# Kernel optimization log

Measured on AMD Instinct MI355X. Metric: run time of the kernel, lower is better.

The kernel has to match this reference:

```python
"""Two-layer interleaved hybrid decoder trunk.

Layer i uses token mixer (i mod 2): even layers use multi-head latent attention
(low-rank compressed KV plus a decoupled rotary key, DeepSeek-V3 style). Odd
layers use stick-breaking attention (sigmoid break probabilities, no softmax, no
positional encoding, strictly causal). Both mixers are swept in 128-query blocks.
Every layer then runs a pre-norm 4-head cross-attention into a fixed set of 256
memory tokens, followed by a pre-norm squared-ReLU MLP. All sub-layers use
RMSNorm pre-normalisation and plain residual adds, and one final RMSNorm is
applied at the end.

Inputs:
  x         (BATCH, SEQ, D_MODEL) float32
  mem       (BATCH, 256, D_MODEL) float32
  positions (BATCH, SEQ) int32, absolute positions used by the rotary key of MLA
  learned parameters, stacked over the layers that use them
Output:
  (BATCH, SEQ, D_MODEL)
"""
import jax, jax.numpy as jnp
from jax import lax

D_MODEL = 1024
BATCH = 8
SEQ = 2048
DEPTH = 2

N_MIXERS = 2
N_MLA_LAYERS = (DEPTH + 1) // 2
N_SB_LAYERS = DEPTH // 2
BLOCK_Q = 128
EPS = 1e-6
MLA_HEADS = 8
MLA_Q_LORA = 384
MLA_KV_LORA = 256
MLA_NOPE = 128
MLA_ROPE = 64
MLA_V = 128
ROPE_THETA = 10000.0
POS_OFFSET_MAX = 4096
SB_HEADS = 8
SB_HEAD_DIM = D_MODEL // SB_HEADS
MEM_LEN = 256
MEM_HEADS = 4
MEM_HEAD_DIM = 128
D_FF = 4 * D_MODEL


NEG_BIG = -1e30


def rmsnorm(x, g):
    xf = x.astype(jnp.float32)
    y = xf * lax.rsqrt(jnp.mean(xf * xf, axis=-1, keepdims=True) + EPS)
    return (y * g.astype(jnp.float32)).astype(x.dtype)


def rope_tables(positions):
    inv_freq = ROPE_THETA ** (-jnp.arange(0, MLA_ROPE, 2, dtype=jnp.float32) / MLA_ROPE)
    ang = positions.astype(jnp.float32)[..., None] * inv_freq
    return jnp.cos(ang)[:, :, None, :], jnp.sin(ang)[:, :, None, :]


def apply_rope(x, cos, sin):
    half = x.shape[-1] // 2
    x1, x2 = x[..., :half], x[..., half:]
    c = cos.astype(x.dtype)
    s = sin.astype(x.dtype)
    return jnp.concatenate([x1 * c - x2 * s, x1 * s + x2 * c], axis=-1)


def blocked_causal_softmax_attn(q, k, v, scale):
    S = q.shape[1]
    outs = []
    for i in range(S // BLOCK_Q):
        lo, hi = i * BLOCK_Q, (i + 1) * BLOCK_Q
        s = jnp.einsum('bqhd,bkhd->bhqk', q[:, lo:hi], k[:, :hi]).astype(jnp.float32) * scale
        causal = (lo + jnp.arange(BLOCK_Q))[:, None] >= jnp.arange(hi)[None, :]
        p = jax.nn.softmax(jnp.where(causal, s, NEG_BIG), axis=-1).astype(v.dtype)
        outs.append(jnp.einsum('bhqk,bkhd->bqhd', p, v[:, :hi]))
    return jnp.concatenate(outs, axis=1)


def mla_mixer(h, cos, sin, w_dkv, g_q, g_kv, w_uq, w_ukv, w_o):
    B, S, _ = h.shape
    lat = h @ w_dkv
    c_q = rmsnorm(lat[..., :MLA_Q_LORA], g_q)
    c_kv = rmsnorm(lat[..., MLA_Q_LORA:MLA_Q_LORA + MLA_KV_LORA], g_kv)
    k_pe = lat[..., MLA_Q_LORA + MLA_KV_LORA:][:, :, None, :]
    q = (c_q @ w_uq).reshape(B, S, MLA_HEADS, MLA_NOPE + MLA_ROPE)
    kv = (c_kv @ w_ukv).reshape(B, S, MLA_HEADS, MLA_NOPE + MLA_V)
    q_pe = apply_rope(q[..., MLA_NOPE:], cos, sin)
    k_pe = apply_rope(k_pe, cos, sin)
    q = jnp.concatenate([q[..., :MLA_NOPE], q_pe], axis=-1)
    k = jnp.concatenate([kv[..., :MLA_NOPE],
                         jnp.broadcast_to(k_pe, (B, S, MLA_HEADS, MLA_ROPE))], axis=-1)
    v = kv[..., MLA_NOPE:]
    o = blocked_causal_softmax_attn(q, k, v, (MLA_NOPE + MLA_ROPE) ** -0.5)
    return o.reshape(B, S, MLA_HEADS * MLA_V) @ w_o


def stick_breaking_mixer(h, w_qkv, w_o):
    B, S, _ = h.shape
    qkv = (h @ w_qkv).reshape(B, S, 3, SB_HEADS, SB_HEAD_DIM)
    q, k, v = qkv[:, :, 0], qkv[:, :, 1], qkv[:, :, 2]
    scale = SB_HEAD_DIM ** -0.5
    outs = []
    for i in range(S // BLOCK_Q):
        lo, hi = i * BLOCK_Q, (i + 1) * BLOCK_Q
        z = jnp.einsum('bqhd,bkhd->bhqk', q[:, lo:hi], k[:, :hi]).astype(jnp.float32) * scale
        strict = jnp.arange(hi)[None, :] < (lo + jnp.arange(BLOCK_Q))[:, None]
        log_fail = jnp.where(strict, -jax.nn.softplus(z), 0.0)
        excl = lax.cumsum(log_fail, axis=3, reverse=True) - log_fail
        a = jnp.where(strict, jnp.exp(jax.nn.log_sigmoid(z) + excl), 0.0)
        outs.append(jnp.einsum('bhqk,bkhd->bqhd', a.astype(v.dtype), v[:, :hi]))
    o = jnp.concatenate(outs, axis=1)
    return o.reshape(B, S, SB_HEADS * SB_HEAD_DIM) @ w_o


def mem_cross_attn(h, m, w_q, w_kv, w_o):
    B, S, _ = h.shape
    q = (h @ w_q).reshape(B, S, MEM_HEADS, MEM_HEAD_DIM)
    kv = (m @ w_kv).reshape(B, m.shape[1], 2, MEM_HEADS, MEM_HEAD_DIM)
    s = jnp.einsum('bqhd,bmhd->bhqm', q, kv[:, :, 0]).astype(jnp.float32) * MEM_HEAD_DIM ** -0.5
    p = jax.nn.softmax(s, axis=-1).astype(h.dtype)
    o = jnp.einsum('bhqm,bmhd->bqhd', p, kv[:, :, 1])
    return o.reshape(B, S, MEM_HEADS * MEM_HEAD_DIM) @ w_o


def sq_relu_mlp(h, w_in, w_out):
    return jnp.square(jax.nn.relu(h @ w_in)) @ w_out


def setup_inputs(seed: int = 0) -> dict:
    key = jax.random.key(seed)
    ks = iter(jax.random.split(key, 32))
    f32 = jnp.float32

    def w(shape, fan_in):
        return jax.random.normal(next(ks), shape, f32) * (fan_in ** -0.5)

    def gain(shape):
        return 1.0 + 0.02 * jax.random.normal(next(ks), shape, f32)

    x = jax.random.normal(next(ks), (BATCH, SEQ, D_MODEL), f32)
    mem = jax.random.normal(next(ks), (BATCH, MEM_LEN, D_MODEL), f32)
    offset = jax.random.randint(next(ks), (BATCH, 1), 0, POS_OFFSET_MAX, dtype=jnp.int32)
    positions = (offset + jnp.arange(SEQ, dtype=jnp.int32)[None, :]).astype(jnp.int32)
    return {
        "x": x,
        "mem": mem,
        "positions": positions,
        "norm_mix": gain((DEPTH, D_MODEL)),
        "norm_cross": gain((DEPTH, D_MODEL)),
        "norm_mem": gain((DEPTH, D_MODEL)),
        "norm_mlp": gain((DEPTH, D_MODEL)),
        "norm_final": gain((D_MODEL,)),
        "mla_w_dkv": w((N_MLA_LAYERS, D_MODEL, MLA_Q_LORA + MLA_KV_LORA + MLA_ROPE), D_MODEL),
        "mla_g_q": gain((N_MLA_LAYERS, MLA_Q_LORA)),
        "mla_g_kv": gain((N_MLA_LAYERS, MLA_KV_LORA)),
        "mla_w_uq": w((N_MLA_LAYERS, MLA_Q_LORA, MLA_HEADS * (MLA_NOPE + MLA_ROPE)), MLA_Q_LORA),
        "mla_w_ukv": w((N_MLA_LAYERS, MLA_KV_LORA, MLA_HEADS * (MLA_NOPE + MLA_V)), MLA_KV_LORA),
        "mla_w_o": w((N_MLA_LAYERS, MLA_HEADS * MLA_V, D_MODEL), MLA_HEADS * MLA_V),
        "sb_w_qkv": w((N_SB_LAYERS, D_MODEL, 3 * SB_HEADS * SB_HEAD_DIM), D_MODEL),
        "sb_w_o": w((N_SB_LAYERS, SB_HEADS * SB_HEAD_DIM, D_MODEL), SB_HEADS * SB_HEAD_DIM),
        "xa_w_q": w((DEPTH, D_MODEL, MEM_HEADS * MEM_HEAD_DIM), D_MODEL),
        "xa_w_kv": w((DEPTH, D_MODEL, 2 * MEM_HEADS * MEM_HEAD_DIM), D_MODEL),
        "xa_w_o": w((DEPTH, MEM_HEADS * MEM_HEAD_DIM, D_MODEL), MEM_HEADS * MEM_HEAD_DIM),
        "mlp_w_in": w((DEPTH, D_MODEL, D_FF), D_MODEL),
        "mlp_w_out": w((DEPTH, D_FF, D_MODEL), D_FF),
    }


def reference(x, mem, positions, norm_mix, norm_cross, norm_mem, norm_mlp, norm_final,
              mla_w_dkv, mla_g_q, mla_g_kv, mla_w_uq, mla_w_ukv, mla_w_o,
              sb_w_qkv, sb_w_o, xa_w_q, xa_w_kv, xa_w_o, mlp_w_in, mlp_w_out):
    cos, sin = rope_tables(positions)
    h = x
    for i in range(DEPTH):
        a = rmsnorm(h, norm_mix[i])
        j = i // N_MIXERS
        if i % N_MIXERS == 0:
            h = h + mla_mixer(a, cos, sin, mla_w_dkv[j], mla_g_q[j], mla_g_kv[j],
                              mla_w_uq[j], mla_w_ukv[j], mla_w_o[j])
        else:
            h = h + stick_breaking_mixer(a, sb_w_qkv[j], sb_w_o[j])
        h = h + mem_cross_attn(rmsnorm(h, norm_cross[i]), rmsnorm(mem, norm_mem[i]),
                               xa_w_q[i], xa_w_kv[i], xa_w_o[i])
        h = h + sq_relu_mlp(rmsnorm(h, norm_mlp[i]), mlp_w_in[i], mlp_w_out[i])
    return rmsnorm(h, norm_final)
```

## Files before the change

kernel.hip:

```cpp
#include <hip/hip_runtime.h>
#include <cstdio>
#include <cstdint>
namespace pg8 {
#define PG8_LAS __attribute__((address_space(3)))
typedef unsigned short bf16_t;
typedef short bf16x8 __attribute__((ext_vector_type(8)));
typedef float f32x4 __attribute__((ext_vector_type(4)));
typedef unsigned u32x4 __attribute__((ext_vector_type(4)));
constexpr int BM = 256, BK = 64, HALF = 128, HTB = HALF * BK * 2  , STAGE_BYTES = 8 * HTB, NXCD = 8, WGM = 8;

__host__ __device__ __forceinline__ int lds_byte(int r, int c) { const int st = (r >> 4) * 2 + (c >> 5), rr = r & 15, cc = c & 31, ob = rr * 64 + cc * 2; return st * 1024 + (ob ^ (((ob >> 9) & 1) << 5)); }
__host__ __device__ __forceinline__ void stage_rc(int b, int& R, int& C) { const int st = b / 1024, sb = b % 1024, swz = sb ^ (((sb >> 9) & 1) << 5); R = (st >> 1) * 16 + swz / 64; C = (st & 1) * 32 + (swz % 64) / 2; }
__host__ __device__ __forceinline__ int perm32(int rho) { const int n = rho >> 4, i = rho & 15; return 8 * (i >> 2) + 4 * n + (i & 3); }

struct Unit { int pm, pn; };
struct Gemm { const bf16_t* A; const bf16_t* Bt; int M, N, K, lda; };

struct StaticOrder {
    int nM, nN, nwg, G, c;
    __host__ __device__ void init(int M, int N, int G_, int c_) { nM = M / BM; nN = N / BM; nwg = nM * nN; G = G_; c = c_; }
    __host__ __device__ bool next(int i, Unit& u) const {
        const long L = (long)i * G + c; if (L >= nwg) return false;
        int wgid = (int)L; { const int q = nwg / NXCD, r = nwg % NXCD, xcd = wgid % NXCD, off = wgid / NXCD; wgid = (xcd < r ? xcd * (q + 1) : r * (q + 1) + (xcd - r) * q) + off; }
        const int nig = WGM * nN, gid = wgid / nig, fm = gid * WGM, gsz = (nM - fm) < WGM ? (nM - fm) : WGM;
        u.pm = fm + ((wgid % nig) % gsz); u.pn = (wgid % nig) / gsz; return true;
    }
};

__device__ __forceinline__ unsigned cvt_pk_bf16(float lo, float hi) { unsigned r; asm volatile("v_cvt_pk_bf16_f32 %0, %1, %2" : "=v"(r) : "v"(lo), "v"(hi)); return r; }

template <class F> struct EpiB {
    static constexpr bool PERM = true;
    F f;
    __device__ __forceinline__ void operator()(const f32x4 (&acc)[2][2][4][2], const Unit& u, int wr, int wc, int fr, int fq) const {
        const int row0 = u.pm * BM + wr * 64 + fr, col0 = u.pn * BM + wc * 32 + 8 * fq;
#pragma unroll
        for (int ai = 0; ai < 2; ++ai)
#pragma unroll
            for (int m = 0; m < 4; ++m) { const int row = row0 + ai * HALF + m * 16;
#pragma unroll
                for (int bj = 0; bj < 2; ++bj) f(row, col0 + bj * HALF, acc[ai][bj][m][0], acc[ai][bj][m][1]); }
    }
};
struct EpiRes {
    static constexpr bool PERM = false;
    const float* base; float* out; int ldc;
    __device__ __forceinline__ void operator()(const f32x4 (&acc)[2][2][4][2], const Unit& u, int wr, int wc, int fr, int fq) const {
        const int row0 = u.pm * BM + wr * 64 + fr, col0 = u.pn * BM + wc * 32 + 4 * fq;
#pragma unroll
        for (int ai = 0; ai < 2; ++ai)
#pragma unroll
            for (int m = 0; m < 4; ++m) { const size_t off = (size_t)(row0 + ai * HALF + m * 16) * ldc + col0;
#pragma unroll
                for (int bj = 0; bj < 2; ++bj)
#pragma unroll
                    for (int n = 0; n < 2; ++n) { const size_t o = off + bj * HALF + n * 16; *(f32x4*)(out + o) = *(const f32x4*)(base + o) + acc[ai][bj][m][n]; } }
    }
};

template <class Epi, class Sched, bool ALIGN_EPI>
__device__ __forceinline__ void gemm_phase(PG8_LAS unsigned char* lds, const Gemm g, const Sched& S, const Epi& E) {
    int tid = threadIdx.x; asm volatile("" : "+v"(tid));
    const int wid = __builtin_amdgcn_readfirstlane(tid >> 6), lane = tid & 63, wr = wid >> 2, wc = wid & 3, fr = lane & 15, fq = lane >> 4;
    const int K = g.K, nt = K / BK;
    unsigned voffA[2], voffB[2];
#pragma unroll
    for (int i = 0; i < 2; ++i) { int R, C; stage_rc(tid * 16 + i * 8192, R, C); const int Rb = Epi::PERM ? ((R & ~31) + perm32(R & 31)) : R;
        voffA[i] = (unsigned)(R * g.lda + C) * 2u; voffB[i] = (unsigned)(Rb * K + C) * 2u; }
    const size_t kstep = (size_t)(BK * 2);
    const size_t hstepA = (size_t)HALF * g.lda * 2, hstepB = (size_t)HALF * K * 2;
    const size_t tstepA = 2 * hstepA, tstepB = 2 * hstepB;
    const unsigned ldsw = (unsigned)wid * 1024u;
    const int aoff = lds_byte(wr * 64 + fr, fq * 8), boff = lds_byte(wc * 32 + fr, fq * 8);
#define PG8_SA(b, h) (((b) * 2 + (h)) * HTB)
#define PG8_SB(b, h) ((4 + (b) * 2 + (h)) * HTB)
#define PG8_STAGE(bufoff, gbase, voff) do { _Pragma("unroll") for (int _i = 0; _i < 2; ++_i) \
        __builtin_amdgcn_global_load_lds((const unsigned*)((const char*)(gbase) + (voff)[_i]), (PG8_LAS unsigned*)(lds + (bufoff) + ldsw + _i * 8192), 16, 0, 0); } while (0)
#define PG8_LDA(dst, b, h) do { _Pragma("unroll") for (int m = 0; m < 4; ++m) _Pragma("unroll") for (int k = 0; k < 2; ++k) dst[m][k] = *(const PG8_LAS bf16x8*)(lds + PG8_SA(b, h) + aoff + m * 2048 + k * 1024); } while (0)
#define PG8_LDB(dst, b, h) do { _Pragma("unroll") for (int n = 0; n < 2; ++n) _Pragma("unroll") for (int k = 0; k < 2; ++k) dst[n][k] = *(const PG8_LAS bf16x8*)(lds + PG8_SB(b, h) + boff + n * 2048 + k * 1024); } while (0)
#define PG8_MMA(ai, bj, At, Bt) do { __builtin_amdgcn_s_setprio(1); _Pragma("unroll") for (int m = 0; m < 4; ++m) _Pragma("unroll") for (int n = 0; n < 2; ++n) _Pragma("unroll") for (int k = 0; k < 2; ++k) \
        acc[ai][bj][m][n] = __builtin_amdgcn_mfma_f32_16x16x32_bf16(Bt[n][k], At[m][k], acc[ai][bj][m][n], 0, 0, 0); __builtin_amdgcn_s_setprio(0); } while (0)
#define PG8_WAIT_V(n) asm volatile("s_waitcnt vmcnt(" #n ")" ::: "memory")
#define PG8_WAIT_L(n) asm volatile("s_waitcnt lgkmcnt(" #n ")" ::: "memory")
#define PG8_BAR __builtin_amdgcn_s_barrier()
#define PG8_SCHED __builtin_amdgcn_sched_barrier(0)
    Unit cur, nxt; int ui = 0;
    if (!S.next(0, cur)) return;
    f32x4 acc[2][2][4][2];
#pragma unroll
    for (int a = 0; a < 2; ++a)
#pragma unroll
        for (int b = 0; b < 2; ++b)
#pragma unroll
            for (int m = 0; m < 4; ++m)
#pragma unroll
                for (int n = 0; n < 2; ++n) acc[a][b][m][n] = (f32x4){0.f, 0.f, 0.f, 0.f};
    bf16x8 At[4][2], B0[2][2], B1[2][2];
    const char* cA = (const char*)g.A + (size_t)cur.pm * tstepA; const char* cB = (const char*)g.Bt + (size_t)cur.pn * tstepB;
    PG8_STAGE(PG8_SB(0, 0), cB, voffB); PG8_STAGE(PG8_SB(0, 1), cB + hstepB, voffB); PG8_STAGE(PG8_SA(0, 0), cA, voffA); PG8_STAGE(PG8_SA(0, 1), cA + hstepA, voffA);
    if (wr == 1) PG8_BAR;
    PG8_WAIT_V(2); PG8_BAR;
    PG8_STAGE(PG8_SB(1, 0), cB + kstep, voffB); PG8_STAGE(PG8_SA(1, 0), cA + kstep, voffA); PG8_STAGE(PG8_SB(1, 1), cB + hstepB + kstep, voffB);
    PG8_WAIT_V(6); PG8_BAR;
    for (;;) {
        const bool has_next = S.next(ui + 1, nxt);
        const char* nA = has_next ? (const char*)g.A + (size_t)nxt.pm * tstepA : cA; const char* nB = has_next ? (const char*)g.Bt + (size_t)nxt.pn * tstepB : cB;
#pragma nounroll
        for (int t = 0; t < nt; t += 2) {
            const bool last = (t == nt - 2);
// ... 228 lines not shown
        if (MODE == MODE_SB) { const int dn = (act && __all(Rrun < -152.0f)) ? 1 : 0; if (lane == 0) flags[wid] = dn; }
    }
    float rli[16];
    if (MODE != MODE_SB) {
        if (hi == 0) li_l[r32] = l_reg;
        asm volatile("s_waitcnt lgkmcnt(0)" ::: "memory");
#pragma unroll
        for (int r = 0; r < 16; ++r) rli[r] = 1.0f / li_l[crow(r, hi)];
    } else {
#pragma unroll
        for (int r = 0; r < 16; ++r) rli[r] = 1.0f;
    }
    bf16_t* Ow = Ob + (size_t)(wid * QBLK) * ostride;
#pragma unroll
    for (int r = 0; r < 16; ++r) { const int orow = crow(r, hi);
#pragma unroll
        for (int d0 = 0; d0 < 4; ++d0) { const float v = o[d0][r] * rli[r]; const float vn = __shfl_xor(v, 1);
            if ((r32 & 1) == 0) *(unsigned*)(Ow + (size_t)orow * ostride + d0 * 32 + r32) = cvtpk(v, vn); } }
    __syncthreads();
}
}
constexpr int NWAVES = 8;
constexpr int BATCH = 8, SEQ = 2048, DM = 1024, T = BATCH * SEQ;
constexpr int MEMLEN = 256, TM = BATCH * MEMLEN;
constexpr int QLORA = 384, KVLORA = 256, ROPE = 64, NLAT = 704, NLATP = 768;
constexpr int HEADS = 8, NOPE = 128, DQK = 192, DV = 128;
constexpr int XH = 4, DFF = 4096;
constexpr float EPS = 1e-6f;
constexpr float LOG2E = 1.4426950408889634f;
constexpr float QSCALE_MLA = 0.07216878364870322f * LOG2E;
constexpr float QSCALE_128 = 0.08838834764831845f * LOG2E;

constexpr size_t MiB = 1u << 20;
constexpr size_t WS_CTL = 0, CTL_ZERO_BYTES = 64 * 1024;
constexpr size_t WS_RS = 1 * MiB / 2;
constexpr size_t WS_WDKV = 1 * MiB;
constexpr size_t WS_WUQ = WS_WDKV + (size_t)NLATP * DM * 2;
constexpr size_t WS_WUKV = WS_WUQ + (size_t)1536 * 384 * 2;
constexpr size_t WS_WO0 = WS_WUKV + (size_t)2048 * 256 * 2;
constexpr size_t WS_WXQ = WS_WO0 + (size_t)DM * DM * 2;
constexpr size_t WS_WXKV = WS_WXQ + 2 * (size_t)512 * DM * 2;
constexpr size_t WS_WXO = WS_WXKV + 2 * (size_t)DM * DM * 2;
constexpr size_t WS_WIN = WS_WXO + 2 * (size_t)DM * 512 * 2;
constexpr size_t WS_WOUT = WS_WIN + 2 * (size_t)DFF * DM * 2;
constexpr size_t WS_WQKV = WS_WOUT + 2 * (size_t)DM * DFF * 2;
constexpr size_t WS_WO1 = WS_WQKV + (size_t)3072 * DM * 2;
constexpr size_t WS_WEND = WS_WO1 + (size_t)DM * DM * 2;
static_assert(WS_WEND <= 56 * MiB, "weights");
constexpr size_t WS_HB = 56 * MiB;
constexpr size_t WS_KVX = 88 * MiB;
constexpr size_t WS_CS = 96 * MiB;
constexpr size_t WS_KPE = 100 * MiB;
constexpr size_t WS_MEMB = 102 * MiB;
constexpr size_t WS_X = 106 * MiB;
constexpr size_t WS_LAT = WS_X;
constexpr size_t WS_OB = WS_X;
constexpr size_t WS_Q = WS_X + 32 * MiB;
constexpr size_t WS_KN = WS_X + 80 * MiB;
constexpr size_t WS_V = WS_X + 112 * MiB;
constexpr size_t WS_K1 = WS_X + 64 * MiB, WS_V1 = WS_X + 96 * MiB;
constexpr size_t WS_QX = WS_X, WS_OX = WS_X + 16 * MiB;
constexpr size_t WS_U = WS_X;
constexpr size_t WS_END = WS_X + 144 * MiB;
static_assert(WS_END <= 256 * MiB, "d_ws map");
constexpr int RS_X = 0, RS_Q = T, RS_KV = 2 * T, RS_H = 3 * T, RS_MEM = 4 * T;
constexpr int CW_BAR = 1024;

constexpr int RING_OFF = 0, RING_BYTES = 131072;
constexpr int LDSCTL_OFF = RING_BYTES, MISC_OFF = LDSCTL_OFF + 320;
constexpr int LDS_BYTES = 147456;

#define GAS __attribute__((address_space(1)))
#define LAS __attribute__((address_space(3)))
typedef unsigned short bf16;
typedef unsigned v4u __attribute__((ext_vector_type(4)));
typedef float f32x4 __attribute__((ext_vector_type(4)));
typedef GAS unsigned gu32;
#define RLX_AGENT __ATOMIC_RELAXED, __HIP_MEMORY_SCOPE_AGENT
#define LDS_WAIT() asm volatile("s_waitcnt lgkmcnt(0)" ::: "memory")
#define VM_WAIT() asm volatile("s_waitcnt vmcnt(0)" ::: "memory")
__device__ __forceinline__ unsigned f2bf(float f) { unsigned u = __builtin_bit_cast(unsigned, f); return (u + 0x7fffu + ((u >> 16) & 1u)) >> 16; }
__device__ __forceinline__ unsigned pk2(float lo, float hi) { return f2bf(lo) | (f2bf(hi) << 16); }
__device__ __forceinline__ float bf2f(unsigned short b) { return __builtin_bit_cast(float, (unsigned)b << 16); }
__device__ __forceinline__ void store8(bf16* p, f32x4 a, f32x4 b) { v4u w; w.x = pg8::cvt_pk_bf16(a[0], a[1]); w.y = pg8::cvt_pk_bf16(a[2], a[3]); w.z = pg8::cvt_pk_bf16(b[0], b[1]); w.w = pg8::cvt_pk_bf16(b[2], b[3]); *(v4u*)p = w; }

#define XB_TMO      128
#define XB_XCNT(j)  (256  + 64 * (j))
#define XB_XSUB(j)  (1280 + 64 * (j))
#define XB_XGEN(j)  (2304 + 64 * (j))
#define XB_TOP      3328
#define XB_TOPGEN   3392
#define XCD_BAR_WORDS 3456
#define XB_SPIN_CAP (1u << 18)
__device__ __forceinline__ unsigned xb_ld(unsigned* p)              { return __hip_atomic_load(p, __ATOMIC_RELAXED, __HIP_MEMORY_SCOPE_AGENT); }
__device__ __forceinline__ unsigned xb_add(unsigned* p, unsigned v) { return __hip_atomic_fetch_add(p, v, __ATOMIC_RELAXED, __HIP_MEMORY_SCOPE_AGENT); }
__device__ __forceinline__ unsigned xb_xcc_id() { return (unsigned)__builtin_amdgcn_s_getreg((3 << 11) | 20) & 0xFu; }
#define XB_SPIN(cond, bar) do { unsigned _sp = 0; while (cond) { __builtin_amdgcn_s_sleep(1); \
    if ((++_sp & 255u) == 0u) { if (xb_ld(&(bar)[XB_TMO])) break; if (_sp > XB_SPIN_CAP) { atomicAdd(&(bar)[XB_TMO], 1u); break; } } } } while (0)
struct XcdBarrier { unsigned* bar; unsigned x; volatile LAS unsigned* st; };
__device__ __forceinline__ XcdBarrier xcd_barrier_post(unsigned* bar, volatile LAS unsigned* st) {
    XcdBarrier b; b.bar = bar; b.x = xb_xcc_id(); b.st = st;
    if (threadIdx.x == 0) (void)xb_add(&bar[XB_XCNT(b.x)], 1u);
    return b;
}
__device__ __forceinline__ void xcd_barrier_complete(unsigned* bar, unsigned x, unsigned& nloc, unsigned& nx) {
    const unsigned G = gridDim.x * gridDim.y * gridDim.z;
    unsigned sum, cnt, mine, sp = 0u;
// ... 17 lines not shown
        if (nloc == 0u) { xcd_barrier_complete(bar, b.x, nloc, nx); b.st[0] = nloc; b.st[1] = nx; }
        const unsigned old = xb_add(&bar[XB_XSUB(b.x)], 1u);
        const unsigned gen = old / nloc;
        if (old + 1u == (gen + 1u) * nloc) {
            __builtin_amdgcn_fence(__ATOMIC_RELEASE, "agent");
            asm volatile("s_waitcnt vmcnt(0)" ::: "memory");
            const unsigned og = xb_add(&bar[XB_TOP], 1u);
            const unsigned tg = og / nx;
            if (og + 1u == (tg + 1u) * nx) xb_add(&bar[XB_TOPGEN], 1u);
            else XB_SPIN(xb_ld(&bar[XB_TOPGEN]) == tg, bar);
            __builtin_amdgcn_fence(__ATOMIC_ACQUIRE, "agent");
            xb_add(&bar[XB_XGEN(b.x)], 1u);
            asm volatile("s_waitcnt vmcnt(0)" ::: "memory");
        } else {
            XB_SPIN(xb_ld(&bar[XB_XGEN(b.x)]) == gen, bar);
            __builtin_amdgcn_fence(__ATOMIC_ACQUIRE, "agent");
            asm volatile("s_waitcnt vmcnt(0)" ::: "memory");
        }
    }
    __syncthreads();
}

__device__ __forceinline__ float wave_sum(float v) {
#pragma unroll
    for (int o = 1; o < 64; o <<= 1) v += __shfl_xor(v, o);
    return v;
}
__device__ __forceinline__ void transpose_item(const float* W, int K, int N, bf16* WT, const float* gain, int permq, LAS float* scr, int item, int lane) {
    const int nblk = N / 32, kb = item / nblk, nb = item % nblk, k0 = 64 * kb, n0 = 32 * nb;
    int src = n0 + (lane & 31);
    if (permq) { const int h = src / DQK; int d = src - h * DQK; if (d >= NOPE) { const int j = d - NOPE; d = NOPE + (j & 1) * 32 + (j >> 1); } src = h * DQK + d; }
#pragma unroll 8
    for (int i = 0; i < 32; ++i) { const int kk = 2 * i + (lane >> 5); const float g = gain ? gain[k0 + kk] : 1.0f; scr[kk * 33 + (lane & 31)] = W[(size_t)(k0 + kk) * N + src] * g; }
    LDS_WAIT(); asm volatile("" ::: "memory");
    const int c = lane & 7;
#pragma unroll
    for (int j = 0; j < 4; ++j) { const int n = (lane >> 3) + 8 * j; const LAS float* s = scr + (8 * c) * 33 + n;
        v4u o; o.x = pk2(s[0 * 33], s[1 * 33]); o.y = pk2(s[2 * 33], s[3 * 33]); o.z = pk2(s[4 * 33], s[5 * 33]); o.w = pk2(s[6 * 33], s[7 * 33]);
        *(GAS v4u*)(WT + (size_t)(n0 + n) * K + k0 + 8 * c) = o; }
    LDS_WAIT(); asm volatile("" ::: "memory");
}
__device__ __forceinline__ void rowstat_1024(const float* xrow, bf16* orow, float* rs, int lane) {
    const GAS f32x4* xr = (const GAS f32x4*)xrow + lane;
    f32x4 v[4]; float s = 0.f;
#pragma unroll
    for (int j = 0; j < 4; ++j) { v[j] = xr[64 * j]; s += (v[j].x * v[j].x + v[j].y * v[j].y) + (v[j].z * v[j].z + v[j].w * v[j].w); }
    const float r = 1.0f / sqrtf(wave_sum(s) * (1.0f / 1024.0f) + EPS);
    if (lane == 0) *rs = r;
    GAS unsigned long long* o8 = (GAS unsigned long long*)orow + lane;
#pragma unroll
    for (int j = 0; j < 4; ++j) o8[64 * j] = (unsigned long long)pk2(v[j].x, v[j].y) | ((unsigned long long)pk2(v[j].z, v[j].w) << 32);
}

struct FLat { bf16* lat; const float* rs;
    __device__ __forceinline__ void operator()(int row, int col, f32x4 v0, f32x4 v1) const { const float s = rs[row]; store8(lat + (size_t)row * NLATP + col, v0 * s, v1 * s); } };
struct FMemKV { bf16* kx; bf16* vx; const float* rs;
    __device__ __forceinline__ void operator()(int row, int col, f32x4 v0, f32x4 v1) const { const float s = rs[row];
        const int b = row >> 8, m = row & 255, t = col >> 9, c = col & 511, h = c >> 7, d = c & 127;
        bf16* p = (t ? vx : kx) + ((size_t)((b * XH + h) * MEMLEN + m)) * 128 + d; store8(p, v0 * s, v1 * s); } };
struct FQ0 { bf16* q; const float* rs; const float2* cs;
    __device__ __forceinline__ void operator()(int row, int col, f32x4 v0, f32x4 v1) const { const float s = rs[row] * QSCALE_MLA; v0 = v0 * s; v1 = v1 * s;
        const int h = col / DQK, d = col - h * DQK;
        if (d >= NOPE) { const float2* c = cs + (size_t)row * 32 + ((d - NOPE) >> 1);
            const float2 c0 = c[0], c1 = c[1], c2 = c[2], c3 = c[3];
            const f32x4 a = v0, b = v1;
            v0[0] = a[0] * c0.x - a[1] * c0.y; v0[1] = a[0] * c0.y + a[1] * c0.x; v0[2] = a[2] * c1.x - a[3] * c1.y; v0[3] = a[2] * c1.y + a[3] * c1.x;
            v1[0] = b[0] * c2.x - b[1] * c2.y; v1[1] = b[0] * c2.y + b[1] * c2.x; v1[2] = b[2] * c3.x - b[3] * c3.y; v1[3] = b[2] * c3.y + b[3] * c3.x; }
        const int bb = row >> 11, si = row & 2047;
        store8(q + ((size_t)((bb * HEADS + h) * SEQ + si)) * DQK + d, v0, v1); } };
struct FKV0 { bf16* kn; bf16* v; const float* rs;
    __device__ __forceinline__ void operator()(int row, int col, f32x4 v0, f32x4 v1) const { const float s = rs[row];
        const int h = col >> 8, j = col & 255, bb = row >> 11, si = row & 2047;
        bf16* p = (j < 128 ? kn : v) + ((size_t)((bb * HEADS + h) * SEQ + si)) * 128 + (j & 127); store8(p, v0 * s, v1 * s); } };
struct FXQ { bf16* qx; const float* rs;
    __device__ __forceinline__ void operator()(int row, int col, f32x4 v0, f32x4 v1) const { const float s = rs[row] * QSCALE_128;
        const int h = col >> 7, d = col & 127, bb = row >> 11, si = row & 2047;
        store8(qx + ((size_t)((bb * XH + h) * SEQ + si)) * 128 + d, v0 * s, v1 * s); } };
struct FUp { bf16* u; const float* rs;
    __device__ __forceinline__ void operator()(int row, int col, f32x4 v0, f32x4 v1) const { const float s = rs[row]; v0 = v0 * s; v1 = v1 * s;
#pragma unroll
        for (int j = 0; j < 4; ++j) { const float a = fmaxf(v0[j], 0.f), b = fmaxf(v1[j], 0.f); v0[j] = a * a; v1[j] = b * b; }
        store8(u + (size_t)row * DFF + col, v0, v1); } };
struct FQKV1 { bf16* q; bf16* k; bf16* v; const float* rs;
    __device__ __forceinline__ void operator()(int row, int col, f32x4 v0, f32x4 v1) const { const int t = col >> 10, c = col & 1023, h = c >> 7, d = c & 127, bb = row >> 11, si = row & 2047;
        const float s = rs[row] * (t == 0 ? QSCALE_128 : 1.0f);
        bf16* p = q + (size_t)t * (32u << 19) + ((size_t)((bb * HEADS + h) * SEQ + si)) * 128 + d; store8(p, v0 * s, v1 * s); } };

struct Args { const float* in[21]; float* out; unsigned char* ws; int ph_lo, ph_hi; };
static_assert(sizeof(Args) == 21 * 8 + 8 + 8 + 8, "Args has no padding");

enum { PH_PRO = 0, PH_DKV, PH_LATSTAT, PH_UQKV, PH_ATT0, PH_WO0, PH_ST1, PH_XQ0, PH_XA0, PH_XO0, PH_ST2, PH_UP0, PH_DN0, PH_ST3,
       PH_QKV1, PH_ATT1, PH_WO1, PH_ST4, PH_XQ1, PH_XA1, PH_XO1, PH_ST5, PH_UP1, PH_DN1, PH_FINAL, NPH };

__global__ void __launch_bounds__(NWAVES * 64, 2) mk_fwd(Args args) {
    extern __shared__ __attribute__((aligned(16))) unsigned char lds_raw[];
    LAS unsigned char* lds = (LAS unsigned char*)lds_raw;
    volatile LAS unsigned* MISC = (volatile LAS unsigned*)(lds + MISC_OFF);
    const int tid = threadIdx.x, lane = tid & 63, wave = __builtin_amdgcn_readfirstlane(tid >> 6);
    const int G = gridDim.x; int vcu; { const int bx = blockIdx.x; vcu = (G % 8 == 0) ? (bx % 8) * (G / 8) + bx / 8 : bx; }
    unsigned char* ws = args.ws;
    gu32* ctl = (gu32*)(ws + WS_CTL);
    for (int u = tid; u < (LDS_BYTES - LDSCTL_OFF) / 4; u += NWAVES * 64) ((LAS unsigned*)(lds + LDSCTL_OFF))[u] = 0u;
    __syncthreads();
    const int lo = args.ph_lo, hi = args.ph_hi;
    const bool one_phase = (hi - lo == 1);
    XcdBarrier bar; bar.bar = (unsigned*)(ctl + CW_BAR); bar.x = 0; bar.st = nullptr;
    if (!one_phase) bar = xcd_barrier_post((unsigned*)(ctl + CW_BAR), MISC + 8);
#define IN(k) (lo <= (k) && (k) < hi)
#define SEAM(k) do { if (IN(k) && IN((k) + 1)) xcd_barrier(bar); } while (0)

    const float* x = args.in[0]; const float* mem = args.in[1]; const int* positions = (const int*)args.in[2];
    const float* norm_mix = args.in[3]; const float* norm_cross = args.in[4]; const float* norm_mem = args.in[5]; const float* norm_mlp = args.in[6]; const float* norm_final = args.in[7];
#define WSL() ({ unsigned char* _p = ws; asm volatile("" : "+s"(_p)); _p; })
#define rsb ((float*)(WSL() + WS_RS))
#define HB ((bf16*)(WSL() + WS_HB))
#define MEMB ((bf16*)(WSL() + WS_MEMB))
#define LAT ((bf16*)(WSL() + WS_LAT))
#define CS ((float2*)(WSL() + WS_CS))
#define KPE ((bf16*)(WSL() + WS_KPE))
#define OB ((bf16*)(WSL() + WS_OB))
#define QB_ ((bf16*)(WSL() + WS_Q))
#define KN ((bf16*)(WSL() + WS_KN))
#define VV ((bf16*)(WSL() + WS_V))
#define K1 ((bf16*)(WSL() + WS_K1))
#define V1 ((bf16*)(WSL() + WS_V1))
#define QX ((bf16*)(WSL() + WS_QX))
#define OX ((bf16*)(WSL() + WS_OX))
#define U ((bf16*)(WSL() + WS_U))
    float* hres = args.out;
    const int gw = vcu * NWAVES + wave, NGW = G * NWAVES;

    if (IN(PH_PRO)) {
        LAS float* scr = (LAS float*)(lds + RING_OFF + wave * 16384);
        struct Job { const float* W; int K, N; size_t dst; const float* gain; int permq; };
        constexpr int NJ = 16;
        for (int j = 0; j < NJ; ++j) {
            Job jb;
            switch (j) {
                case 0: jb = {args.in[8], DM, NLAT, WS_WDKV, norm_mix, 0}; break;
                case 1: jb = {args.in[11], QLORA, 1536, WS_WUQ, args.in[9], 1}; break;
                case 2: jb = {args.in[12], KVLORA, 2048, WS_WUKV, args.in[10], 0}; break;
                case 3: jb = {args.in[13], DM, DM, WS_WO0, nullptr, 0}; break;
                case 4: jb = {args.in[16], DM, 512, WS_WXQ, norm_cross, 0}; break;
                case 5: jb = {args.in[16] + (size_t)DM * 512, DM, 512, WS_WXQ + (size_t)512 * DM * 2, norm_cross + DM, 0}; break;
                case 6: jb = {args.in[17], DM, DM, WS_WXKV, norm_mem, 0}; break;
                case 7: jb = {args.in[17] + (size_t)DM * DM, DM, DM, WS_WXKV + (size_t)DM * DM * 2, norm_mem + DM, 0}; break;
                case 8: jb = {args.in[18], 512, DM, WS_WXO, nullptr, 0}; break;
                case 9: jb = {args.in[18] + (size_t)512 * DM, 512, DM, WS_WXO + (size_t)DM * 512 * 2, nullptr, 0}; break;
                case 10: jb = {args.in[19], DM, DFF, WS_WIN, norm_mlp, 0}; break;
                case 11: jb = {args.in[19] + (size_t)DM * DFF, DM, DFF, WS_WIN + (size_t)DFF * DM * 2, norm_mlp + DM, 0}; break;
                case 12: jb = {args.in[20], DFF, DM, WS_WOUT, nullptr, 0}; break;
                case 13: jb = {args.in[20] + (size_t)DFF * DM, DFF, DM, WS_WOUT + (size_t)DM * DFF * 2, nullptr, 0}; break;
                case 14: jb = {args.in[14], DM, 3072, WS_WQKV, norm_mix + DM, 0}; break;
                default: jb = {args.in[15], DM, DM, WS_WO1, nullptr, 0}; break;
            }
            const int nitems = (jb.K / 64) * (jb.N / 32);
            for (int it = gw; it < nitems; it += NGW) transpose_item(jb.W, jb.K, jb.N, (bf16*)(WSL() + jb.dst), jb.gain, jb.permq, scr, it, lane);
        }
        { GAS v4u* z = (GAS v4u*)(WSL() + WS_WDKV + (size_t)NLAT * DM * 2); const int n16 = (NLATP - NLAT) * DM * 2 / 16;
            for (int i = blockIdx.x * (NWAVES * 64) + tid; i < n16; i += G * NWAVES * 64) z[i] = (v4u){0u, 0u, 0u, 0u}; }
        for (int i = blockIdx.x * (NWAVES * 64) + tid; i < T * 32; i += G * NWAVES * 64) {
            const int tok = i >> 5, f = i & 31;
            const float inv = powf(10000.0f, -(float)(2 * f) / 64.0f);
            const float ang = (float)positions[tok] * inv;
            CS[i] = make_float2(cosf(ang), sinf(ang));
        }
        for (int m = gw; m < T; m += NGW) rowstat_1024(x + (size_t)m * DM, HB + (size_t)m * DM, rsb + RS_X + m, lane);
        for (int m = gw; m < TM; m += NGW) rowstat_1024(mem + (size_t)m * DM, MEMB + (size_t)m * DM, rsb + RS_MEM + m, lane);
    }
    SEAM(PH_PRO);

    if (IN(PH_DKV)) {
        { pg8::Gemm g{HB, (const bf16*)(WSL() + WS_WDKV), T, NLATP, DM, DM}; pg8::StaticOrder S; S.init(T, NLATP, G, (int)blockIdx.x);
          pg8::EpiB<FLat> E{{LAT, rsb + RS_X}}; pg8::gemm_phase<pg8::EpiB<FLat>, pg8::StaticOrder, true>(lds + RING_OFF, g, S, E); }
        for (int l = 0; l < 2; ++l) {
          pg8::Gemm g{MEMB, (const bf16*)(WSL() + WS_WXKV + (size_t)l * DM * DM * 2), TM, DM, DM, DM}; pg8::StaticOrder S; S.init(TM, DM, G, (int)((blockIdx.x + 64 - 32 * l) % G));
          bf16* kx = (bf16*)(WSL() + WS_KVX + (size_t)l * 4 * MiB);
          pg8::EpiB<FMemKV> E{{kx, kx + (size_t)TM * 512, rsb + RS_MEM}}; pg8::gemm_phase<pg8::EpiB<FMemKV>, pg8::StaticOrder, true>(lds + RING_OFF, g, S, E); }
    }
    SEAM(PH_DKV);

    if (IN(PH_LATSTAT)) {
        for (int m = gw; m < T; m += NGW) {
            const bf16* lr = LAT + (size_t)m * NLATP; float sq = 0.f, skv = 0.f;
#pragma unroll
            for (int j = 0; j < 3; ++j) { const int c = j * 64 + lane; const unsigned long long w = *(const GAS unsigned long long*)(lr + 4 * c);
                const float a0 = bf2f((unsigned short)w), a1 = bf2f((unsigned short)(w >> 16)), a2 = bf2f((unsigned short)(w >> 32)), a3 = bf2f((unsigned short)(w >> 48));
                const float s = (a0 * a0 + a1 * a1) + (a2 * a2 + a3 * a3);
                if (c < 96) sq += s; else if (c < 160) skv += s; }
            sq = wave_sum(sq); skv = wave_sum(skv);
            if (lane == 0) { rsb[RS_Q + m] = 1.0f / sqrtf(sq * (1.0f / QLORA) + EPS); rsb[RS_KV + m] = 1.0f / sqrtf(skv * (1.0f / KVLORA) + EPS); }
            if (lane < 32) { const float x1 = bf2f(lr[640 + lane]), x2 = bf2f(lr[672 + lane]); const float2 c = CS[(size_t)m * 32 + lane];
                *(GAS unsigned*)(KPE + (size_t)m * 64 + 2 * lane) = pk2(x1 * c.x - x2 * c.y, x1 * c.y + x2 * c.x); }
        }
    }
    SEAM(PH_LATSTAT);

    if (IN(PH_UQKV)) {
        { pg8::Gemm g{LAT, (const bf16*)(WSL() + WS_WUQ), T, 1536, QLORA, NLATP}; pg8::StaticOrder S; S.init(T, 1536, G, (int)blockIdx.x);
          pg8::EpiB<FQ0> E{{QB_, rsb + RS_Q, CS}}; pg8::gemm_phase<pg8::EpiB<FQ0>, pg8::StaticOrder, true>(lds + RING_OFF, g, S, E); }
        { pg8::Gemm g{LAT + QLORA, (const bf16*)(WSL() + WS_WUKV), T, 2048, KVLORA, NLATP}; pg8::StaticOrder S; S.init(T, 2048, G, (int)((blockIdx.x + 128) % G));
          pg8::EpiB<FKV0> E{{KN, VV, rsb + RS_KV}}; pg8::gemm_phase<pg8::EpiB<FKV0>, pg8::StaticOrder, true>(lds + RING_OFF, g, S, E); }
    }
    SEAM(PH_UQKV);

    if (IN(PH_ATT0)) {
        for (int pu = vcu; pu < 256; pu += G) { const int bh = pu >> 2, s = pu & 3, b = bh >> 3, h = bh & 7;
            for (int pass = 0; pass < 2; ++pass) { const int qb = pass ? s : 7 - s;
                att::attn_unit<att::MODE_MLA>(lds + RING_OFF, QB_ + ((size_t)bh * SEQ + qb * 256) * DQK, KN + (size_t)bh * SEQ * 128, KPE + (size_t)b * SEQ * 64, VV + (size_t)bh * SEQ * 128,
                    OB + ((size_t)b * SEQ + qb * 256) * DM + h * 128, DM, qb * 256, 0); } }
    }
    SEAM(PH_ATT0);

    for (int layer = 0; layer < 2; ++layer) {
        const int PB = layer ? PH_WO1 : PH_WO0;
        if (layer == 1) {
            if (IN(PH_QKV1)) { pg8::Gemm g{HB, (const bf16*)(WSL() + WS_WQKV), T, 3072, DM, DM}; pg8::StaticOrder S; S.init(T, 3072, G, (int)blockIdx.x);
                pg8::EpiB<FQKV1> E{{QB_, K1, V1, rsb + RS_H}}; pg8::gemm_phase<pg8::EpiB<FQKV1>, pg8::StaticOrder, true>(lds + RING_OFF, g, S, E); }
            SEAM(PH_QKV1);
            if (IN(PH_ATT1)) {
                for (int u = vcu; u < 512; u += G) { const int bh = u >> 3, qb = u & 7, b = bh >> 3, h = bh & 7;
                    att::attn_unit<att::MODE_SB>(lds + RING_OFF, QB_ + ((size_t)bh * SEQ + qb * 256) * 128, K1 + (size_t)bh * SEQ * 128, nullptr, V1 + (size_t)bh * SEQ * 128,
                        OB + ((size_t)b * SEQ + qb * 256) * DM + h * 128, DM, qb * 256, 0); }
            }
            SEAM(PH_ATT1);
        }
        if (IN(PB)) { pg8::Gemm g{OB, (const bf16*)(ws + (layer ? WS_WO1 : WS_WO0)), T, DM, DM, DM}; pg8::StaticOrder S; S.init(T, DM, G, (int)blockIdx.x);
            pg8::EpiRes E{layer ? hres : x, hres, DM}; pg8::gemm_phase<pg8::EpiRes, pg8::StaticOrder, true>(lds + RING_OFF, g, S, E); }
        SEAM(PB);
        if (IN(PB + 1)) { for (int m = gw; m < T; m += NGW) rowstat_1024(hres + (size_t)m * DM, HB + (size_t)m * DM, rsb + RS_H + m, lane); }
        SEAM(PB + 1);
        if (IN(PB + 2)) { pg8::Gemm g{HB, (const bf16*)(WSL() + WS_WXQ + (size_t)layer * 512 * DM * 2), T, 512, DM, DM}; pg8::StaticOrder S; S.init(T, 512, G, (int)blockIdx.x);
            pg8::EpiB<FXQ> E{{QX, rsb + RS_H}}; pg8::gemm_phase<pg8::EpiB<FXQ>, pg8::StaticOrder, true>(lds + RING_OFF, g, S, E); }
        SEAM(PB + 2);
        if (IN(PB + 3)) { const bf16* kx = (const bf16*)(WSL() + WS_KVX + (size_t)layer * 4 * MiB); const bf16* vx = kx + (size_t)TM * 512;
            for (int u = vcu; u < 256; u += G) { const int bh = u >> 3, qb = u & 7, b = bh >> 2, h = bh & 3;
                att::attn_unit<att::MODE_CROSS>(lds + RING_OFF, QX + ((size_t)bh * SEQ + qb * 256) * 128, kx + (size_t)bh * MEMLEN * 128, nullptr, vx + (size_t)bh * MEMLEN * 128,
                    OX + ((size_t)b * SEQ + qb * 256) * 512 + h * 128, 512, 0, MEMLEN); } }
        SEAM(PB + 3);
        if (IN(PB + 4)) { pg8::Gemm g{OX, (const bf16*)(WSL() + WS_WXO + (size_t)layer * DM * 512 * 2), T, DM, 512, 512}; pg8::StaticOrder S; S.init(T, DM, G, (int)blockIdx.x);
            pg8::EpiRes E{hres, hres, DM}; pg8::gemm_phase<pg8::EpiRes, pg8::StaticOrder, true>(lds + RING_OFF, g, S, E); }
        SEAM(PB + 4);
        if (IN(PB + 5)) { for (int m = gw; m < T; m += NGW) rowstat_1024(hres + (size_t)m * DM, HB + (size_t)m * DM, rsb + RS_H + m, lane); }
        SEAM(PB + 5);
        if (IN(PB + 6)) { pg8::Gemm g{HB, (const bf16*)(WSL() + WS_WIN + (size_t)layer * DFF * DM * 2), T, DFF, DM, DM}; pg8::StaticOrder S; S.init(T, DFF, G, (int)blockIdx.x);
            pg8::EpiB<FUp> E{{U, rsb + RS_H}}; pg8::gemm_phase<pg8::EpiB<FUp>, pg8::StaticOrder, true>(lds + RING_OFF, g, S, E); }
        SEAM(PB + 6);
        if (IN(PB + 7)) { pg8::Gemm g{U, (const bf16*)(WSL() + WS_WOUT + (size_t)layer * DM * DFF * 2), T, DM, DFF, DFF}; pg8::StaticOrder S; S.init(T, DM, G, (int)blockIdx.x);
            pg8::EpiRes E{hres, hres, DM}; pg8::gemm_phase<pg8::EpiRes, pg8::StaticOrder, true>(lds + RING_OFF, g, S, E); }
        SEAM(PB + 7);
        if (layer == 0) {
            if (IN(PH_ST3)) { for (int m = gw; m < T; m += NGW) rowstat_1024(hres + (size_t)m * DM, HB + (size_t)m * DM, rsb + RS_H + m, lane); }
            SEAM(PH_ST3);
        } else {
            if (IN(PH_FINAL)) {
                for (int m = gw; m < T; m += NGW) {
                    GAS f32x4* xr = (GAS f32x4*)(hres + (size_t)m * DM) + lane; const GAS f32x4* gr = (const GAS f32x4*)norm_final + lane;
                    f32x4 v[4]; float s = 0.f;
#pragma unroll
                    for (int j = 0; j < 4; ++j) { v[j] = xr[64 * j]; s += (v[j].x * v[j].x + v[j].y * v[j].y) + (v[j].z * v[j].z + v[j].w * v[j].w); }
                    const float r = 1.0f / sqrtf(wave_sum(s) * (1.0f / 1024.0f) + EPS);
#pragma unroll
                    for (int j = 0; j < 4; ++j) xr[64 * j] = v[j] * r * gr[64 * j];
                }
            }
        }
    }
#undef IN
#undef SEAM
}

#ifndef MK_N_LAUNCHES
#define MK_N_LAUNCHES 1
#endif
extern "C" void kernel_launch(void* const* d_in, const int* in_sizes, int n_in, void* d_out, int out_size, void* d_ws, size_t ws_size, hipStream_t stream) {
    static int grid = 0;
    if (grid == 0) {
        if (n_in != 21 || in_sizes[0] != T * DM || out_size != T * DM || ws_size < WS_END) { fprintf(stderr, "kernel_launch: unexpected shapes (n_in %d, in0 %d, out %d, ws %zu)\n", n_in, n_in > 0 ? in_sizes[0] : -1, out_size, ws_size); grid = -1; return; }
        int dev = 0, cus = 0, per_cu = 0;
        if (hipGetDevice(&dev) != hipSuccess || hipDeviceGetAttribute(&cus, hipDeviceAttributeMultiprocessorCount, dev) != hipSuccess) { grid = -1; return; }
        if (hipFuncSetAttribute((const void*)mk_fwd, hipFuncAttributeMaxDynamicSharedMemorySize, LDS_BYTES) != hipSuccess) { fprintf(stderr, "kernel_launch: hipFuncSetAttribute failed\n"); grid = -1; return; }
        if (hipOccupancyMaxActiveBlocksPerMultiprocessor(&per_cu, (const void*)mk_fwd, NWAVES * 64, LDS_BYTES) != hipSuccess || per_cu < 1)
            fprintf(stderr, "kernel_launch: note: occupancy query reports %d workgroups per CU\n", per_cu);
        (void)hipGetLastError();
        grid = cus;
    }
    if (grid < 0) return;
    (void)hipMemsetAsync((char*)d_ws + WS_CTL, 0, CTL_ZERO_BYTES, stream);
    Args a{};
    for (int i = 0; i < 21; ++i) a.in[i] = (const float*)d_in[i];
    a.out = (float*)d_out; a.ws = (unsigned char*)d_ws;
#if MK_N_LAUNCHES == 1
    a.ph_lo = 0; a.ph_hi = NPH;
    hipLaunchKernelGGL(mk_fwd, dim3(grid), dim3(NWAVES * 64), LDS_BYTES, stream, a);
#else
    for (int p = 0; p < NPH; ++p) { a.ph_lo = p; a.ph_hi = p + 1; hipLaunchKernelGGL(mk_fwd, dim3(grid), dim3(NWAVES * 64), LDS_BYTES, stream, a); }
#endif
}
```

Before: 1.687 ms.

## Fuse RMSNorm row statistics into residual GEMM epilogues, dropping rowstat phases

```diff
diff --git a/kernel.hip b/kernel.hip
--- a/kernel.hip
+++ b/kernel.hip
@@ -37,9 +37,9 @@
 #pragma unroll
         for (int ai = 0; ai < 2; ++ai)
 #pragma unroll
-            for (int m = 0; m < 4; ++m) { const int row = row0 + ai * HALF + m * 16;
-#pragma unroll
-                for (int bj = 0; bj < 2; ++bj) f(row, col0 + bj * HALF, acc[ai][bj][m][0], acc[ai][bj][m][1]); }
+            for (int m = 0; m < 4; ++m) { const int row = row0 + ai * HALF + m * 16; const float rsc = f.rowscale(row);
+#pragma unroll
+                for (int bj = 0; bj < 2; ++bj) f(row, col0 + bj * HALF, acc[ai][bj][m][0] * rsc, acc[ai][bj][m][1] * rsc); }
     }
 };
 struct EpiRes {
@@ -55,6 +55,26 @@
                 for (int bj = 0; bj < 2; ++bj)
 #pragma unroll
                     for (int n = 0; n < 2; ++n) { const size_t o = off + bj * HALF + n * 16; *(f32x4*)(out + o) = *(const f32x4*)(base + o) + acc[ai][bj][m][n]; } }
+    }
+};
+
+struct EpiResN {
+    static constexpr bool PERM = true;
+    const float* base; float* out; bf16_t* hb; float* ssqp;
+    __device__ __forceinline__ void operator()(const f32x4 (&acc)[2][2][4][2], const Unit& u, int wr, int wc, int fr, int fq) const {
+        const int row0 = u.pm * BM + wr * 64 + fr, col0 = u.pn * BM + wc * 32 + 8 * fq;
+#pragma unroll
+        for (int ai = 0; ai < 2; ++ai)
+#pragma unroll
+            for (int m = 0; m < 4; ++m) { const int row = row0 + ai * HALF + m * 16; float ss = 0.f;
+#pragma unroll
+                for (int bj = 0; bj < 2; ++bj) { const size_t o = (size_t)row * 1024 + col0 + bj * HALF;
+                    const f32x4 a = *(const f32x4*)(base + o) + acc[ai][bj][m][0], b = *(const f32x4*)(base + o + 4) + acc[ai][bj][m][1];
+                    *(f32x4*)(out + o) = a; *(f32x4*)(out + o + 4) = b;
+                    u32x4 w; w.x = cvt_pk_bf16(a[0], a[1]); w.y = cvt_pk_bf16(a[2], a[3]); w.z = cvt_pk_bf16(b[0], b[1]); w.w = cvt_pk_bf16(b[2], b[3]); *(u32x4*)(hb + o) = w;
+                    ss += ((a[0] * a[0] + a[1] * a[1]) + (a[2] * a[2] + a[3] * a[3])) + ((b[0] * b[0] + b[1] * b[1]) + (b[2] * b[2] + b[3] * b[3])); }
+                ss += __shfl_xor(ss, 16); ss += __shfl_xor(ss, 32);
+                if (fq == 0) ssqp[(size_t)row * 16 + u.pn * 4 + wc] = ss; }
     }
 };
 
@@ -389,7 +409,8 @@
 constexpr size_t WS_CS = 96 * MiB;
 constexpr size_t WS_KPE = 100 * MiB;
 constexpr size_t WS_MEMB = 102 * MiB;
-constexpr size_t WS_X = 106 * MiB;
+constexpr size_t WS_SSQ = 106 * MiB;
+constexpr size_t WS_X = 107 * MiB;
 constexpr size_t WS_LAT = WS_X;
 constexpr size_t WS_OB = WS_X;
 constexpr size_t WS_Q = WS_X + 32 * MiB;
@@ -513,14 +534,21 @@
     for (int j = 0; j < 4; ++j) o8[64 * j] = (unsigned long long)pk2(v[j].x, v[j].y) | ((unsigned long long)pk2(v[j].z, v[j].w) << 32);
 }
 
+__device__ __forceinline__ float rs_from_partials(const float* ssqp, int row) {
+    const f32x4* p = (const f32x4*)(ssqp + (size_t)row * 16); const f32x4 a = p[0], b = p[1], c = p[2], d = p[3];
+    const float s = (((a[0] + a[1]) + (a[2] + a[3])) + ((b[0] + b[1]) + (b[2] + b[3]))) + (((c[0] + c[1]) + (c[2] + c[3])) + ((d[0] + d[1]) + (d[2] + d[3])));
+    return 1.0f / sqrtf(s * (1.0f / 1024.0f) + EPS); }
 struct FLat { bf16* lat; const float* rs;
-    __device__ __forceinline__ void operator()(int row, int col, f32x4 v0, f32x4 v1) const { const float s = rs[row]; store8(lat + (size_t)row * NLATP + col, v0 * s, v1 * s); } };
+    __device__ __forceinline__ float rowscale(int row) const { return rs[row]; }
+    __device__ __forceinline__ void operator()(int row, int col, f32x4 v0, f32x4 v1) const { store8(lat + (size_t)row * NLATP + col, v0, v1); } };
 struct FMemKV { bf16* kx; bf16* vx; const float* rs;
-    __device__ __forceinline__ void operator()(int row, int col, f32x4 v0, f32x4 v1) const { const float s = rs[row];
+    __device__ __forceinline__ float rowscale(int row) const { return rs[row]; }
+    __device__ __forceinline__ void operator()(int row, int col, f32x4 v0, f32x4 v1) const {
         const int b = row >> 8, m = row & 255, t = col >> 9, c = col & 511, h = c >> 7, d = c & 127;
-        bf16* p = (t ? vx : kx) + ((size_t)((b * XH + h) * MEMLEN + m)) * 128 + d; store8(p, v0 * s, v1 * s); } };
+        bf16* p = (t ? vx : kx) + ((size_t)((b * XH + h) * MEMLEN + m)) * 128 + d; store8(p, v0, v1); } };
 struct FQ0 { bf16* q; const float* rs; const float2* cs;
-    __device__ __forceinline__ void operator()(int row, int col, f32x4 v0, f32x4 v1) const { const float s = rs[row] * QSCALE_MLA; v0 = v0 * s; v1 = v1 * s;
+    __device__ __forceinline__ float rowscale(int row) const { return rs[row] * QSCALE_MLA; }
+    __device__ __forceinline__ void operator()(int row, int col, f32x4 v0, f32x4 v1) const {
         const int h = col / DQK, d = col - h * DQK;
         if (d >= NOPE) { const float2* c = cs + (size_t)row * 32 + ((d - NOPE) >> 1);
             const float2 c0 = c[0], c1 = c[1], c2 = c[2], c3 = c[3];
@@ -530,28 +558,32 @@
         const int bb = row >> 11, si = row & 2047;
         store8(q + ((size_t)((bb * HEADS + h) * SEQ + si)) * DQK + d, v0, v1); } };
 struct FKV0 { bf16* kn; bf16* v; const float* rs;
-    __device__ __forceinline__ void operator()(int row, int col, f32x4 v0, f32x4 v1) const { const float s = rs[row];
+    __device__ __forceinline__ float rowscale(int row) const { return rs[row]; }
+    __device__ __forceinline__ void operator()(int row, int col, f32x4 v0, f32x4 v1) const {
         const int h = col >> 8, j = col & 255, bb = row >> 11, si = row & 2047;
-        bf16* p = (j < 128 ? kn : v) + ((size_t)((bb * HEADS + h) * SEQ + si)) * 128 + (j & 127); store8(p, v0 * s, v1 * s); } };
-struct FXQ { bf16* qx; const float* rs;
-    __device__ __forceinline__ void operator()(int row, int col, f32x4 v0, f32x4 v1) const { const float s = rs[row] * QSCALE_128;
+        bf16* p = (j < 128 ? kn : v) + ((size_t)((bb * HEADS + h) * SEQ + si)) * 128 + (j & 127); store8(p, v0, v1); } };
+struct FXQ { bf16* qx; const float* ssqp;
+    __device__ __forceinline__ float rowscale(int row) const { return rs_from_partials(ssqp, row) * QSCALE_128; }
+    __device__ __forceinline__ void operator()(int row, int col, f32x4 v0, f32x4 v1) const {
         const int h = col >> 7, d = col & 127, bb = row >> 11, si = row & 2047;
-        store8(qx + ((size_t)((bb * XH + h) * SEQ + si)) * 128 + d, v0 * s, v1 * s); } };
-struct FUp { bf16* u; const float* rs;
-    __device__ __forceinline__ void operator()(int row, int col, f32x4 v0, f32x4 v1) const { const float s = rs[row]; v0 = v0 * s; v1 = v1 * s;
+        store8(qx + ((size_t)((bb * XH + h) * SEQ + si)) * 128 + d, v0, v1); } };
+struct FUp { bf16* u; const float* ssqp;
+    __device__ __forceinline__ float rowscale(int row) const { return rs_from_partials(ssqp, row); }
+    __device__ __forceinline__ void operator()(int row, int col, f32x4 v0, f32x4 v1) const {
 #pragma unroll
         for (int j = 0; j < 4; ++j) { const float a = fmaxf(v0[j], 0.f), b = fmaxf(v1[j], 0.f); v0[j] = a * a; v1[j] = b * b; }
         store8(u + (size_t)row * DFF + col, v0, v1); } };
-struct FQKV1 { bf16* q; bf16* k; bf16* v; const float* rs;
+struct FQKV1 { bf16* q; bf16* k; bf16* v; const float* ssqp;
+    __device__ __forceinline__ float rowscale(int row) const { return rs_from_partials(ssqp, row); }
     __device__ __forceinline__ void operator()(int row, int col, f32x4 v0, f32x4 v1) const { const int t = col >> 10, c = col & 1023, h = c >> 7, d = c & 127, bb = row >> 11, si = row & 2047;
-        const float s = rs[row] * (t == 0 ? QSCALE_128 : 1.0f);
+        const float s = (t == 0 ? QSCALE_128 : 1.0f);
         bf16* p = q + (size_t)t * (32u << 19) + ((size_t)((bb * HEADS + h) * SEQ + si)) * 128 + d; store8(p, v0 * s, v1 * s); } };
 
 struct Args { const float* in[21]; float* out; unsigned char* ws; int ph_lo, ph_hi; };
 static_assert(sizeof(Args) == 21 * 8 + 8 + 8 + 8, "Args has no padding");
 
-enum { PH_PRO = 0, PH_DKV, PH_LATSTAT, PH_UQKV, PH_ATT0, PH_WO0, PH_ST1, PH_XQ0, PH_XA0, PH_XO0, PH_ST2, PH_UP0, PH_DN0, PH_ST3,
-       PH_QKV1, PH_ATT1, PH_WO1, PH_ST4, PH_XQ1, PH_XA1, PH_XO1, PH_ST5, PH_UP1, PH_DN1, PH_FINAL, NPH };
+enum { PH_PRO = 0, PH_DKV, PH_LATSTAT, PH_UQKV, PH_ATT0, PH_WO0, PH_XQ0, PH_XA0, PH_XO0, PH_UP0, PH_DN0,
+       PH_QKV1, PH_ATT1, PH_WO1, PH_XQ1, PH_XA1, PH_XO1, PH_UP1, PH_DN1, PH_FINAL, NPH };
 
 __global__ void __launch_bounds__(NWAVES * 64, 2) mk_fwd(Args args) {
     extern __shared__ __attribute__((aligned(16))) unsigned char lds_raw[];
@@ -588,6 +620,7 @@
 #define QX ((bf16*)(WSL() + WS_QX))
 #define OX ((bf16*)(WSL() + WS_OX))
 #define U ((bf16*)(WSL() + WS_U))
+#define SSQP ((float*)(WSL() + WS_SSQ))
     float* hres = args.out;
     const int gw = vcu * NWAVES + wave, NGW = G * NWAVES;
 
@@ -677,7 +710,7 @@
         const int PB = layer ? PH_WO1 : PH_WO0;
         if (layer == 1) {
             if (IN(PH_QKV1)) { pg8::Gemm g{HB, (const bf16*)(WSL() + WS_WQKV), T, 3072, DM, DM}; pg8::StaticOrder S; S.init(T, 3072, G, (int)blockIdx.x);
-                pg8::EpiB<FQKV1> E{{QB_, K1, V1, rsb + RS_H}}; pg8::gemm_phase<pg8::EpiB<FQKV1>, pg8::StaticOrder, true>(lds + RING_OFF, g, S, E); }
+                pg8::EpiB<FQKV1> E{{QB_, K1, V1, SSQP}}; pg8::gemm_phase<pg8::EpiB<FQKV1>, pg8::StaticOrder, true>(lds + RING_OFF, g, S, E); }
             SEAM(PH_QKV1);
             if (IN(PH_ATT1)) {
                 for (int u = vcu; u < 512; u += G) { const int bh = u >> 3, qb = u & 7, b = bh >> 3, h = bh & 7;
@@ -686,34 +719,27 @@
             }
             SEAM(PH_ATT1);
         }
-        if (IN(PB)) { pg8::Gemm g{OB, (const bf16*)(ws + (layer ? WS_WO1 : WS_WO0)), T, DM, DM, DM}; pg8::StaticOrder S; S.init(T, DM, G, (int)blockIdx.x);
-            pg8::EpiRes E{layer ? hres : x, hres, DM}; pg8::gemm_phase<pg8::EpiRes, pg8::StaticOrder, true>(lds + RING_OFF, g, S, E); }
+        if (IN(PB)) { pg8::Gemm g{OB, (const bf16*)(WSL() + (layer ? WS_WO1 : WS_WO0)), T, DM, DM, DM}; pg8::StaticOrder S; S.init(T, DM, G, (int)blockIdx.x);
+            pg8::EpiResN E{layer ? hres : x, hres, HB, SSQP}; pg8::gemm_phase<pg8::EpiResN, pg8::StaticOrder, true>(lds + RING_OFF, g, S, E); }
         SEAM(PB);
-        if (IN(PB + 1)) { for (int m = gw; m < T; m += NGW) rowstat_1024(hres + (size_t)m * DM, HB + (size_t)m * DM, rsb + RS_H + m, lane); }
+        if (IN(PB + 1)) { pg8::Gemm g{HB, (const bf16*)(WSL() + WS_WXQ + (size_t)layer * 512 * DM * 2), T, 512, DM, DM}; pg8::StaticOrder S; S.init(T, 512, G, (int)blockIdx.x);
+            pg8::EpiB<FXQ> E{{QX, SSQP}}; pg8::gemm_phase<pg8::EpiB<FXQ>, pg8::StaticOrder, true>(lds + RING_OFF, g, S, E); }
         SEAM(PB + 1);
-        if (IN(PB + 2)) { pg8::Gemm g{HB, (const bf16*)(WSL() + WS_WXQ + (size_t)layer * 512 * DM * 2), T, 512, DM, DM}; pg8::StaticOrder S; S.init(T, 512, G, (int)blockIdx.x);
-            pg8::EpiB<FXQ> E{{QX, rsb + RS_H}}; pg8::gemm_phase<pg8::EpiB<FXQ>, pg8::StaticOrder, true>(lds + RING_OFF, g, S, E); }
-        SEAM(PB + 2);
-        if (IN(PB + 3)) { const bf16* kx = (const bf16*)(WSL() + WS_KVX + (size_t)layer * 4 * MiB); const bf16* vx = kx + (size_t)TM * 512;
+        if (IN(PB + 2)) { const bf16* kx = (const bf16*)(WSL() + WS_KVX + (size_t)layer * 4 * MiB); const bf16* vx = kx + (size_t)TM * 512;
             for (int u = vcu; u < 256; u += G) { const int bh = u >> 3, qb = u & 7, b = bh >> 2, h = bh & 3;
                 att::attn_unit<att::MODE_CROSS>(lds + RING_OFF, QX + ((size_t)bh * SEQ + qb * 256) * 128, kx + (size_t)bh * MEMLEN * 128, nullptr, vx + (size_t)bh * MEMLEN * 128,
                     OX + ((size_t)b * SEQ + qb * 256) * 512 + h * 128, 512, 0, MEMLEN); } }
+        SEAM(PB + 2);
+        if (IN(PB + 3)) { pg8::Gemm g{OX, (const bf16*)(WSL() + WS_WXO + (size_t)layer * DM * 512 * 2), T, DM, 512, 512}; pg8::StaticOrder S; S.init(T, DM, G, (int)blockIdx.x);
+            pg8::EpiResN E{hres, hres, HB, SSQP}; pg8::gemm_phase<pg8::EpiResN, pg8::StaticOrder, true>(lds + RING_OFF, g, S, E); }
         SEAM(PB + 3);
-        if (IN(PB + 4)) { pg8::Gemm g{OX, (const bf16*)(WSL() + WS_WXO + (size_t)layer * DM * 512 * 2), T, DM, 512, 512}; pg8::StaticOrder S; S.init(T, DM, G, (int)blockIdx.x);
-            pg8::EpiRes E{hres, hres, DM}; pg8::gemm_phase<pg8::EpiRes, pg8::StaticOrder, true>(lds + RING_OFF, g, S, E); }
+        if (IN(PB + 4)) { pg8::Gemm g{HB, (const bf16*)(WSL() + WS_WIN + (size_t)layer * DFF * DM * 2), T, DFF, DM, DM}; pg8::StaticOrder S; S.init(T, DFF, G, (int)blockIdx.x);
+            pg8::EpiB<FUp> E{{U, SSQP}}; pg8::gemm_phase<pg8::EpiB<FUp>, pg8::StaticOrder, true>(lds + RING_OFF, g, S, E); }
         SEAM(PB + 4);
-        if (IN(PB + 5)) { for (int m = gw; m < T; m += NGW) rowstat_1024(hres + (size_t)m * DM, HB + (size_t)m * DM, rsb + RS_H + m, lane); }
+        if (IN(PB + 5)) { pg8::Gemm g{U, (const bf16*)(WSL() + WS_WOUT + (size_t)layer * DM * DFF * 2), T, DM, DFF, DFF}; pg8::StaticOrder S; S.init(T, DM, G, (int)blockIdx.x);
+            pg8::EpiResN E{hres, hres, HB, SSQP}; pg8::gemm_phase<pg8::EpiResN, pg8::StaticOrder, true>(lds + RING_OFF, g, S, E); }
         SEAM(PB + 5);
-        if (IN(PB + 6)) { pg8::Gemm g{HB, (const bf16*)(WSL() + WS_WIN + (size_t)layer * DFF * DM * 2), T, DFF, DM, DM}; pg8::StaticOrder S; S.init(T, DFF, G, (int)blockIdx.x);
-            pg8::EpiB<FUp> E{{U, rsb + RS_H}}; pg8::gemm_phase<pg8::EpiB<FUp>, pg8::StaticOrder, true>(lds + RING_OFF, g, S, E); }
-        SEAM(PB + 6);
-        if (IN(PB + 7)) { pg8::Gemm g{U, (const bf16*)(WSL() + WS_WOUT + (size_t)layer * DM * DFF * 2), T, DM, DFF, DFF}; pg8::StaticOrder S; S.init(T, DM, G, (int)blockIdx.x);
-            pg8::EpiRes E{hres, hres, DM}; pg8::gemm_phase<pg8::EpiRes, pg8::StaticOrder, true>(lds + RING_OFF, g, S, E); }
-        SEAM(PB + 7);
-        if (layer == 0) {
-            if (IN(PH_ST3)) { for (int m = gw; m < T; m += NGW) rowstat_1024(hres + (size_t)m * DM, HB + (size_t)m * DM, rsb + RS_H + m, lane); }
-            SEAM(PH_ST3);
-        } else {
+        if (layer == 1) {
             if (IN(PH_FINAL)) {
                 for (int m = gw; m < T; m += NGW) {
                     GAS f32x4* xr = (GAS f32x4*)(hres + (size_t)m * DM) + lane; const GAS f32x4* gr = (const GAS f32x4*)norm_final + lane;
```

Result: faster. 1.653 ms (-2.0%).
